# Kernel tuning notes

Hardware: AMD Instinct MI355X
Metric: run time of the kernel (lower is better)

## Reference

```python
"""Hybrid bidirectional encoder trunk (DEPTH layers), run on two request groups with shared weights.

Each layer: h = RMSNorm(x); one combined input projection of h is partitioned into three parallel
head groups: (A) a multi-scale centred pooling mixer (4 channel groups, windows 2/4/8/16),
(B) bidirectional grouped-query self-attention with per-head RMS-normalised q/k and 2-D axial rotary
positions on a GRID_W-wide token grid, swept in 128-query blocks, and (C) 4-head cross-attention into
256 memory tokens. Every group has its own SiLU gate path from the same projection. Gated group outputs
are concatenated, passed through one output projection, RMS-normalised (sandwich norm) and added to x.

Inputs:  x_prompt (BATCH, SEQ, D_MODEL), x_sample (DEC_BATCH, DEC_SEQ, D_MODEL),
         mem_prompt (BATCH, 256, D_MODEL), mem_sample (DEC_BATCH, 256, D_MODEL), per-layer stacked weights.
Outputs: (y_prompt (BATCH, SEQ, D_MODEL), y_sample (DEC_BATCH, DEC_SEQ, D_MODEL)).
"""
import jax, jax.numpy as jnp
from jax import lax
import numpy as np

D_MODEL = 1024
BATCH = 16
SEQ = 2048
DEPTH = 2
DEC_BATCH = 4
DEC_SEQ = 4096

GRID_W = 64
N_MEM = 256
HEAD_DIM = 64
N_HEADS = 8
N_KV_HEADS = 2
ATTN_W = N_HEADS * HEAD_DIM
KV_W = N_KV_HEADS * HEAD_DIM
POOL_W = 256
POOL_WINDOWS = (2, 4, 8, 16)
POOL_GROUP = POOL_W // len(POOL_WINDOWS)
N_XHEADS = 4
XATTN_W = N_XHEADS * HEAD_DIM
MIX_W = POOL_W + ATTN_W + XATTN_W
IN_W = 2 * POOL_W + 2 * ATTN_W + 2 * KV_W + 2 * XATTN_W
Q_BLOCK = 128
ROPE_THETA = 10000.0
ROPE_PAIRS = HEAD_DIM // 4
EPS = 1e-6


def rms_norm(x, g):
    xf = x.astype(jnp.float32)
    y = xf * lax.rsqrt(jnp.mean(xf * xf, axis=-1, keepdims=True) + EPS)
    return (y * g.astype(jnp.float32)).astype(x.dtype)


def axial_rope(T):
    rows = T // GRID_W
    row = jnp.repeat(jnp.arange(rows), GRID_W).astype(jnp.float32)
    col = jnp.tile(jnp.arange(GRID_W), rows).astype(jnp.float32)
    freqs = ROPE_THETA ** (-jnp.arange(ROPE_PAIRS, dtype=jnp.float32) / ROPE_PAIRS)
    ang = jnp.stack([row[:, None] * freqs, col[:, None] * freqs], axis=1)
    return jnp.cos(ang), jnp.sin(ang)


def apply_rope(x, cos, sin):
    B, T, H, D = x.shape
    xr = x.astype(jnp.float32).reshape(B, T, H, 2, 2, ROPE_PAIRS)
    a, b = xr[..., 0, :], xr[..., 1, :]
    c, s = cos[None, :, None], sin[None, :, None]
    out = jnp.stack([a * c - b * s, b * c + a * s], axis=-2)
    return out.reshape(B, T, H, D).astype(x.dtype)


def multiscale_pool(u, pool_w, pool_scale):
    B, T, _ = u.shape
    uf = u.astype(jnp.float32)
    cs = jnp.concatenate([jnp.zeros((B, 1, POOL_W), jnp.float32), jnp.cumsum(uf, axis=1)], axis=1)
    t = jnp.arange(T)
    outs = []
    for g, w in enumerate(POOL_WINDOWS):
        lo = jnp.clip(t - w // 2, 0, T)
        hi = jnp.clip(t + w - w // 2, 0, T)
        sl = slice(g * POOL_GROUP, (g + 1) * POOL_GROUP)
        csg = cs[:, :, sl]
        cnt = (hi - lo).astype(jnp.float32)[None, :, None]
        mean = (jnp.take(csg, hi, axis=1) - jnp.take(csg, lo, axis=1)) / cnt
        d = (mean - uf[:, :, sl]).astype(u.dtype)
        outs.append(jnp.einsum('btc,cd->btd', d, pool_w[g]))
    return jnp.concatenate(outs, axis=-1) * pool_scale


def block_self_attention(q, k, v):
    B, T, H, D = q.shape
    G = H // N_KV_HEADS
    nb = T // Q_BLOCK
    qb = q.reshape(B, nb, Q_BLOCK, N_KV_HEADS, G, D).transpose(1, 0, 2, 3, 4, 5)
    scale = D ** -0.5

    def one_block(qblk):
        s = jnp.einsum('bqkgd,bskd->bkgqs', qblk, k, preferred_element_type=jnp.float32) * scale
        p = jax.nn.softmax(s, axis=-1)
        return jnp.einsum('bkgqs,bskd->bqkgd', p.astype(v.dtype), v)

    o = lax.map(one_block, qb)
    return o.transpose(1, 0, 2, 3, 4, 5).reshape(B, T, H * D)


def memory_attention(q, k, v):
    B, T, XH, D = q.shape
    s = jnp.einsum('bthd,bmhd->bhtm', q, k, preferred_element_type=jnp.float32) * (D ** -0.5)
    p = jax.nn.softmax(s, axis=-1)
    return jnp.einsum('bhtm,bmhd->bthd', p.astype(v.dtype), v).reshape(B, T, XH * D)


SPLITS = [int(i) for i in np.cumsum([POOL_W, POOL_W, ATTN_W, KV_W, KV_W, ATTN_W, XATTN_W])]


def hybrid_layer(x, mem, cos, sin, norm_pre, norm_post, w_in, pool_w, pool_scale,
                 q_norm, k_norm, mem_norm, w_mem_kv, w_out):
    B, T, _ = x.shape
    h = rms_norm(x, norm_pre)
    z = jnp.einsum('btd,de->bte', h, w_in)
    u_pool, g_pool, q, k, v, g_attn, q_x, g_x = jnp.split(z, SPLITS, axis=-1)

    pool_out = multiscale_pool(u_pool, pool_w, pool_scale) * jax.nn.silu(g_pool)

    q = apply_rope(rms_norm(q.reshape(B, T, N_HEADS, HEAD_DIM), q_norm), cos, sin)
    k = apply_rope(rms_norm(k.reshape(B, T, N_KV_HEADS, HEAD_DIM), k_norm), cos, sin)
    v = v.reshape(B, T, N_KV_HEADS, HEAD_DIM)
    attn_out = block_self_attention(q, k, v) * jax.nn.silu(g_attn)

    mh = rms_norm(mem, mem_norm)
    kv_m = jnp.einsum('bmd,de->bme', mh, w_mem_kv)
    k_m, v_m = jnp.split(kv_m, [XATTN_W], axis=-1)
    M = mem.shape[1]
    x_out = memory_attention(q_x.reshape(B, T, N_XHEADS, HEAD_DIM),
                             k_m.reshape(B, M, N_XHEADS, HEAD_DIM),
                             v_m.reshape(B, M, N_XHEADS, HEAD_DIM)) * jax.nn.silu(g_x)

    mix = jnp.concatenate([pool_out, attn_out, x_out], axis=-1)
    y = jnp.einsum('bte,ed->btd', mix, w_out)
    return x + rms_norm(y, norm_post)


def run_trunk(x, mem, norm_pre, norm_post, w_in, pool_w, pool_scale,
              q_norm, k_norm, mem_norm, w_mem_kv, w_out):
    cos, sin = axial_rope(x.shape[1])
    for l in range(DEPTH):
        x = hybrid_layer(x, mem, cos, sin, norm_pre[l], norm_post[l], w_in[l], pool_w[l], pool_scale[l],
                         q_norm[l], k_norm[l], mem_norm[l], w_mem_kv[l], w_out[l])
    return x


def setup_inputs(seed: int = 0) -> dict:
    key = jax.random.key(seed)
    ks = jax.random.split(key, 16)
    f32 = jnp.float32

    def gain(k, shape):
        return 1.0 + 0.02 * jax.random.normal(k, shape, f32)

    return {
        "x_prompt": jax.random.normal(ks[0], (BATCH, SEQ, D_MODEL), f32),
        "x_sample": jax.random.normal(ks[1], (DEC_BATCH, DEC_SEQ, D_MODEL), f32),
        "mem_prompt": jax.random.normal(ks[2], (BATCH, N_MEM, D_MODEL), f32),
        "mem_sample": jax.random.normal(ks[3], (DEC_BATCH, N_MEM, D_MODEL), f32),
        "norm_pre": gain(ks[4], (DEPTH, D_MODEL)),
        "norm_post": gain(ks[5], (DEPTH, D_MODEL)),
        "w_in": jax.random.normal(ks[6], (DEPTH, D_MODEL, IN_W), f32) * D_MODEL ** -0.5,
        "pool_w": jax.random.normal(ks[7], (DEPTH, len(POOL_WINDOWS), POOL_GROUP, POOL_GROUP), f32) * POOL_GROUP ** -0.5,
        "pool_scale": 1.0 + 0.1 * jax.random.normal(ks[8], (DEPTH, POOL_W), f32),
        "q_norm": gain(ks[9], (DEPTH, HEAD_DIM)),
        "k_norm": gain(ks[10], (DEPTH, HEAD_DIM)),
        "mem_norm": gain(ks[11], (DEPTH, D_MODEL)),
        "w_mem_kv": jax.random.normal(ks[12], (DEPTH, D_MODEL, 2 * XATTN_W), f32) * D_MODEL ** -0.5,
        "w_out": jax.random.normal(ks[13], (DEPTH, MIX_W, D_MODEL), f32) * MIX_W ** -0.5,
    }


def reference(x_prompt, x_sample, mem_prompt, mem_sample, norm_pre, norm_post, w_in, pool_w, pool_scale,
              q_norm, k_norm, mem_norm, w_mem_kv, w_out):
    y_prompt = run_trunk(x_prompt, mem_prompt, norm_pre, norm_post, w_in, pool_w, pool_scale,
                         q_norm, k_norm, mem_norm, w_mem_kv, w_out)
    y_sample = run_trunk(x_sample, mem_sample, norm_pre, norm_post, w_in, pool_w, pool_scale,
                         q_norm, k_norm, mem_norm, w_mem_kv, w_out)
    return (y_prompt, y_sample)
```

## Files before the change

### kernel.hip

```cpp
#include <hip/hip_runtime.h>
#include <hip/hip_cooperative_groups.h>
#include <stdint.h>
#include <cstdio>
namespace cg = cooperative_groups;

typedef unsigned short bf16_t;
typedef short bf16x8 __attribute__((ext_vector_type(8)));
typedef float f32x4 __attribute__((ext_vector_type(4)));
typedef float f32x16 __attribute__((ext_vector_type(16)));
typedef unsigned u32x4 __attribute__((ext_vector_type(4)));
typedef unsigned u32x2 __attribute__((ext_vector_type(2)));
typedef __bf16 bf16x2_t __attribute__((ext_vector_type(2)));
typedef float f32x2_t __attribute__((ext_vector_type(2)));
#define DI __device__ __forceinline__

constexpr int NTOK = 49152;
constexpr int NPROMPT = 32768;
constexpr int DM = 1024;
constexpr int INW = 2304;
constexpr int NMEMTOK = 5120;
constexpr int DEPTH = 2;
constexpr float EPS = 1e-6f;
constexpr float L2E = 1.4426950408889634f;

// ... 132 lines not shown
          _Pragma("unroll") for (int i = 0; i < TI; ++i) tf[i] = *(const bf16x8*)(smem + (CUR) + b_base + i * 2048 + fr_off); \
          _Pragma("unroll") for (int ti = 0; ti < TI; ++ti) { \
              _Pragma("unroll") for (int fi = 0; fi < 4; ++fi) acc[fi][ti] = mfma16(wf[fi], tf[ti], acc[fi][ti]); \
              if (DO_ST) { if (ti < 4) *(u32x4*)(smem + (NXT) + st_off + ti * 8192) = ra[ti]; else *(u32x4*)(smem + (NXT) + 32768 + st_off + (ti - 4) * 8192) = rb[ti - 4]; } \
              __builtin_amdgcn_sched_barrier(0); } } \
        { bf16x8 wf[4], tf[TI]; \
          _Pragma("unroll") for (int i = 0; i < 4; ++i) wf[i] = *(const bf16x8*)(smem + (CUR) + a_base + i * 2048 + (fr_off ^ 64)); \
          _Pragma("unroll") for (int i = 0; i < TI; ++i) tf[i] = *(const bf16x8*)(smem + (CUR) + b_base + i * 2048 + (fr_off ^ 64)); \
          _Pragma("unroll") for (int ti = 0; ti < TI; ++ti) { \
              _Pragma("unroll") for (int fi = 0; fi < 4; ++fi) acc[fi][ti] = mfma16(wf[fi], tf[ti], acc[fi][ti]); \
              if (DO_LD) { if (ti < 4) ra[ti] = GA(ti, KTL); else rb[ti - 4] = GB(ti - 4, KTL); } \
              __builtin_amdgcn_sched_barrier(0); } } }
    G_LOAD(0);
    G_STORE(0);
    G_LOAD(1);
    lds_barrier();
    for (int kt = 0; kt < 14; kt += 2) {
        G_STEP(0, 65536, kt + 2, true, true);
        lds_barrier();
        G_STEP(65536, 0, kt + 3, true, true);
        lds_barrier();
    }
    G_STEP(0, 65536, 0, true, false);
    lds_barrier();
    G_STEP(65536, 0, 0, false, false);
    lds_barrier();
#undef G_LOAD
#undef G_STORE
#undef G_STEP
#undef GA
#undef GB

    const int cb = n0 + wn * 64;
    const int tokb = m0 + wm * 128 + r16;
    if (MODE == 1) {
#pragma unroll
        for (int ti = 0; ti < TI; ++ti) {
            bf16_t* rowp = e.C + (size_t)(tokb + ti * 16) * 1024 + cb + 4 * q4;
#pragma unroll
            for (int fi = 0; fi < 4; ++fi) {
                u32x2 o; o.x = pk_bf16(acc[fi][ti][0], acc[fi][ti][1]); o.y = pk_bf16(acc[fi][ti][2], acc[fi][ti][3]);
                *(u32x2*)(rowp + fi * 16) = o;
            }
        }
    } else if (MODE == 2) {
        if (cb < 256) {
#pragma unroll
            for (int ti = 0; ti < TI; ++ti) {
                bf16_t* rowp = e.C + (size_t)(tokb + ti * 16) * 256 + cb + 4 * q4;
#pragma unroll
                for (int fi = 0; fi < 4; ++fi) {
                    u32x2 o; o.x = pk_bf16(acc[fi][ti][0], acc[fi][ti][1]); o.y = pk_bf16(acc[fi][ti][2], acc[fi][ti][3]);
                    *(u32x2*)(rowp + fi * 16) = o;
                }
            }
        } else {
            const int hx = (cb - 256) >> 6;
#pragma unroll
            for (int ti = 0; ti < TI; ++ti) {
                const int mt = tokb + ti * 16, b = mt >> 8, m = mt & 255;
                bf16_t* bp = e.VT + ((size_t)(b * 4 + hx) * 64) * 256 + m;
#pragma unroll
                for (int fi = 0; fi < 4; ++fi)
#pragma unroll
                    for (int i = 0; i < 4; ++i) bp[(size_t)(fi * 16 + 4 * q4 + i) * 256] = (bf16_t)(pk_bf16(acc[fi][ti][i], 0.f) & 0xffffu);
            }
        }
    } else {
        if (cb >= 512 && cb < 1152) {
            const bool isq = cb < 1024;
            const float* gn = isq ? e.qn : e.kn;
            const float osc = isq ? 0.125f : 1.0f;
            f32x4 g[4];
#pragma unroll
            for (int fi = 0; fi < 4; ++fi) g[fi] = *(const f32x4*)(gn + fi * 16 + 4 * q4);
#pragma unroll
            for (int ti = 0; ti < TI; ++ti) {
                const int tok = tokb + ti * 16;
                float ss = 0.f;
#pragma unroll
                for (int fi = 0; fi < 4; ++fi)
#pragma unroll
                    for (int i = 0; i < 4; ++i) ss += acc[fi][ti][i] * acc[fi][ti][i];
                ss += __shfl_xor(ss, 16); ss += __shfl_xor(ss, 32);
                const float rinv = rsqrtf(ss * (1.0f / 64.0f) + EPS);
                const int t = (tok < NPROMPT) ? (tok & 2047) : (tok & 4095);
                const int rowi = t >> 6, coli = t & 63;
                const f32x4* rt = (const f32x4*)(e.rope + (rowi * 16 + 4 * q4) * 2);
                const f32x4* ct = (const f32x4*)(e.rope + (coli * 16 + 4 * q4) * 2);
                const f32x4 r01 = rt[0], r23 = rt[1], c01 = ct[0], c23 = ct[1];
                const float rc[4] = {r01[0], r01[2], r23[0], r23[2]}, rs[4] = {r01[1], r01[3], r23[1], r23[3]};
                const float cc[4] = {c01[0], c01[2], c23[0], c23[2]}, cs[4] = {c01[1], c01[3], c23[1], c23[3]};
                float o[4][4];
#pragma unroll
                for (int i = 0; i < 4; ++i) {
                    const float a0 = acc[0][ti][i] * rinv * g[0][i], b0 = acc[1][ti][i] * rinv * g[1][i];
                    const float a1 = acc[2][ti][i] * rinv * g[2][i], b1 = acc[3][ti][i] * rinv * g[3][i];
                    o[0][i] = (a0 * rc[i] - b0 * rs[i]) * osc; o[1][i] = (b0 * rc[i] + a0 * rs[i]) * osc;
                    o[2][i] = (a1 * cc[i] - b1 * cs[i]) * osc; o[3][i] = (b1 * cc[i] + a1 * cs[i]) * osc;
                }
                bf16_t* rowp = e.C + (size_t)tok * INW + cb + 4 * q4;
#pragma unroll
                for (int fi = 0; fi < 4; ++fi) {
                    u32x2 w; w.x = pk_bf16(o[fi][0], o[fi][1]); w.y = pk_bf16(o[fi][2], o[fi][3]);
                    *(u32x2*)(rowp + fi * 16) = w;
                }
            }
        } else if (cb >= 1152 && cb < 1280) {
            const int kvh = (cb - 1152) >> 6;
#pragma unroll
            for (int ti = 0; ti < TI; ++ti) {
                const int tok = tokb + ti * 16;
                bf16_t* bp; size_t T;
                if (tok < NPROMPT) { const int b = tok >> 11, t = tok & 2047; T = 2048; bp = e.VT + ((size_t)(b * 2 + kvh) * 64) * 2048 + t; }
                else { const int b = (tok - NPROMPT) >> 12, t = tok & 4095; T = 4096; bp = e.VT + (size_t)NPROMPT * 128 + ((size_t)(b * 2 + kvh) * 64) * 4096 + t; }
#pragma unroll
                for (int fi = 0; fi < 4; ++fi)
#pragma unroll
                    for (int i = 0; i < 4; ++i) bp[(size_t)(fi * 16 + 4 * q4 + i) * T] = (bf16_t)(pk_bf16(acc[fi][ti][i], 0.f) & 0xffffu);
            }
        } else {
            const int kind = (cb < 256) ? 0 : ((cb >= 1792 && cb < 2048) ? 2 : 1);
#pragma unroll
            for (int ti = 0; ti < TI; ++ti) {
                bf16_t* rowp = e.C + (size_t)(tokb + ti * 16) * INW + cb + 4 * q4;
#pragma unroll
                for (int fi = 0; fi < 4; ++fi) {
                    float v[4];
#pragma unroll
                    for (int i = 0; i < 4; ++i) { const float x = acc[fi][ti][i]; v[i] = (kind == 0) ? x : ((kind == 2) ? x * 0.125f : silu_f(x)); }
                    u32x2 o; o.x = pk_bf16(v[0], v[1]); o.y = pk_bf16(v[2], v[3]);
                    *(u32x2*)(rowp + fi * 16) = o;
                }
            }
        }
    }
}

#define SB_() __builtin_amdgcn_sched_barrier(0)
#define KFRAG(KS, KB) (*(const bf16x8*)(kp + (KB) * 4096 + k_off + ((((KS) * 2 + h) ^ kswz) << 4)))
#define VFRAG(KK, DB) (*(const bf16x8*)(vp + (DB) * 4096 + v_off + ((((KK) * 2 + h) ^ vswz) << 4)))
#define EXP4(S, I0) { _Pragma("unroll") for (int i_ = (I0); i_ < (I0) + 4; ++i_) { S[i_] = __builtin_amdgcn_exp2f(S[i_] * L2E - mb); rs += S[i_]; } }
#define EXP4F(S, I0) { f32x2_t a_ = {S[(I0)], S[(I0) + 1]}, b_ = {S[(I0) + 2], S[(I0) + 3]}; \
        a_ = a_ * (f32x2_t){L2E, L2E} - (f32x2_t){mb, mb}; b_ = b_ * (f32x2_t){L2E, L2E} - (f32x2_t){mb, mb}; \
        S[(I0)] = __builtin_amdgcn_exp2f(a_.x); S[(I0) + 1] = __builtin_amdgcn_exp2f(a_.y); S[(I0) + 2] = __builtin_amdgcn_exp2f(b_.x); S[(I0) + 3] = __builtin_amdgcn_exp2f(b_.y); \
        rs2 += (f32x2_t){S[(I0)], S[(I0) + 1]} + (f32x2_t){S[(I0) + 2], S[(I0) + 3]}; }
#define EXPQ(S, I0) { if (FIXM) EXP4F(S, I0) else EXP4(S, I0) }
#define PACK8(S, I0) ({ u32x4 t_; t_.x = pk_bf16(S[(I0)], S[(I0) + 1]); t_.y = pk_bf16(S[(I0) + 2], S[(I0) + 3]); t_.z = pk_bf16(S[(I0) + 4], S[(I0) + 5]); t_.w = pk_bf16(S[(I0) + 6], S[(I0) + 7]); __builtin_bit_cast(bf16x8, t_); })
DI float max8(const f32x16& s, int i0, float mx) {
    mx = fmaxf(fmaxf(mx, s[i0]), s[i0 + 1]); mx = fmaxf(fmaxf(mx, s[i0 + 2]), s[i0 + 3]);
    mx = fmaxf(fmaxf(mx, s[i0 + 4]), s[i0 + 5]); mx = fmaxf(fmaxf(mx, s[i0 + 6]), s[i0 + 7]);
    return mx;
}
template <bool DO_PV, bool DO_QK, bool FIXM>
DI void attn_step(f32x16& s0, f32x16& s1, f32x16& n0, f32x16& n1, const bf16x8 (&pp)[4], bf16x8 (&pc)[4],
                  f32x16& o0, f32x16& o1, float& m, float& lsum, const bf16x8 (&qf)[4],
                  const unsigned char* kp, const unsigned char* vp, int k_off, int kswz, int v_off, int vswz, int h) {
    bf16x8 va0, vb0, va1, vb1, va2, vb2, va3, vb3, ka0, kb0, ka1, kb1, ka2, kb2, ka3, kb3;
    if (DO_PV) { va0 = VFRAG(0, 0); vb0 = VFRAG(0, 1); va1 = VFRAG(1, 0); vb1 = VFRAG(1, 1); }
    float mx = s0[0];
    if (DO_PV) o0 = mfma32(va0, pp[0], o0);
    if (!FIXM) mx = max8(s0, 0, mx);
    SB_();
    if (DO_PV) { o1 = mfma32(vb0, pp[0], o1); va2 = VFRAG(2, 0); vb2 = VFRAG(2, 1); }
    if (!FIXM) mx = max8(s0, 8, mx);
    SB_();
    if (DO_PV) { o0 = mfma32(va1, pp[1], o0); va3 = VFRAG(3, 0); vb3 = VFRAG(3, 1); }
    if (!FIXM) mx = max8(s1, 0, mx);
    SB_();
    if (DO_PV) o1 = mfma32(vb1, pp[1], o1);
    bool need = false; float alpha = 1.0f;
    if (!FIXM) {
        mx = max8(s1, 8, mx);
        mx = xhalf_max(mx);
        need = mx > m + 5.5f;
        const float mnew = need ? mx : m;
        alpha = __builtin_amdgcn_exp2f((m - mnew) * L2E);
        m = mnew;
    }
    const float mb = m * L2E;
    float rs = 0.f; f32x2_t rs2 = {0.f, 0.f};
    SB_();
    if (DO_PV) o0 = mfma32(va2, pp[2], o0);
    if (DO_QK) { ka0 = KFRAG(0, 0); kb0 = KFRAG(0, 1); }
    EXPQ(s0, 0);
    SB_();
    if (DO_PV) o1 = mfma32(vb2, pp[2], o1);
    if (DO_QK) { ka1 = KFRAG(1, 0); kb1 = KFRAG(1, 1); }
    EXPQ(s0, 4);
    SB_();
    if (DO_PV) o0 = mfma32(va3, pp[3], o0);
    EXPQ(s0, 8);
    SB_();
    if (DO_PV) o1 = mfma32(vb3, pp[3], o1);
    EXPQ(s0, 12);
    SB_();
    if (DO_QK) { n0 = mfma32(ka0, qf[0], (f32x16){0.f, 0.f, 0.f, 0.f, 0.f, 0.f, 0.f, 0.f, 0.f, 0.f, 0.f, 0.f, 0.f, 0.f, 0.f, 0.f}); ka2 = KFRAG(2, 0); kb2 = KFRAG(2, 1); }
    EXPQ(s1, 0);
    SB_();
    if (DO_QK) { n1 = mfma32(kb0, qf[0], (f32x16){0.f, 0.f, 0.f, 0.f, 0.f, 0.f, 0.f, 0.f, 0.f, 0.f, 0.f, 0.f, 0.f, 0.f, 0.f, 0.f}); ka3 = KFRAG(3, 0); kb3 = KFRAG(3, 1); }
    EXPQ(s1, 4);
    SB_();
    if (DO_QK) n0 = mfma32(ka1, qf[1], n0);
    EXPQ(s1, 8);
    SB_();
    if (DO_QK) n1 = mfma32(kb1, qf[1], n1);
    EXPQ(s1, 12);
    SB_();
    if (DO_QK) n0 = mfma32(ka2, qf[2], n0);
    pc[0] = PACK8(s0, 0);
    SB_();
    if (DO_QK) n1 = mfma32(kb2, qf[2], n1);
    pc[1] = PACK8(s0, 8);
    SB_();
    if (DO_QK) n0 = mfma32(ka3, qf[3], n0);
    pc[2] = PACK8(s1, 0);
    SB_();
    if (DO_QK) n1 = mfma32(kb3, qf[3], n1);
    pc[3] = PACK8(s1, 8);
    if (FIXM) lsum += rs2.x + rs2.y; else lsum = lsum * alpha + rs;
    SB_();
    if (!FIXM) {
        if (__builtin_amdgcn_ballot_w64(need)) {
#pragma unroll
            for (int i = 0; i < 16; ++i) { o0[i] *= alpha; o1[i] *= alpha; }
        }
    }
}

template <bool FIXM>
DI void attn_item(const bf16_t* __restrict__ Q, int ldq, const bf16_t* __restrict__ K, int ldk, const bf16_t* __restrict__ VT, int ldv,
                  int nkeys, bf16_t* __restrict__ O, const bf16_t* __restrict__ G, unsigned char* smem, float mfix) {
    const int tid = opaque_tid(), lane = tid & 63, wave = tid >> 6;
    const int r = lane & 31, h = lane >> 5;
    bf16x8 qf[4];
    {
        const bf16_t* qp = Q + (size_t)(wave * 32 + r) * ldq + h * 8;
#pragma unroll
        for (int ks = 0; ks < 4; ++ks) qf[ks] = *(const bf16x8*)(qp + ks * 16);
    }
    const int lrow = tid >> 3, lc = tid & 7;
    const bf16_t* Kg = K + (size_t)lrow * ldk + lc * 8;
    const bf16_t* Vg = VT + (size_t)lrow * ldv + lc * 8;
    const int st_off = lrow * 128 + ((lc ^ ((lrow >> 1) & 7)) << 4);
    const int pr = (r & ~12) | ((r & 4) << 1) | ((r & 8) >> 1);
    const int kswz = (pr >> 1) & 7, vswz = (r >> 1) & 7;
    const int k_off = pr * 128, v_off = r * 128;
    const int nt = nkeys >> 6;

    f32x16 o0, o1, sa0, sa1, sb0, sb1;
#pragma unroll
    for (int i = 0; i < 16; ++i) { o0[i] = 0.f; o1[i] = 0.f; }
    float m = FIXM ? mfix : -1e30f, lsum = 0.f;
    bf16x8 pa[4], pb[4];

    u32x4 rk, rv;
#define A_LOAD(U) { const int kt_ = ((U) + 2 < nt) ? (U) + 2 : nt - 1; rk = *(const u32x4*)(Kg + (size_t)(kt_ * 64) * ldk); rv = *(const u32x4*)(Vg + (U) * 64); }
#define A_STORE(OFF) { *(u32x4*)(smem + (OFF) + st_off) = rk; *(u32x4*)(smem + (OFF) + 8192 + st_off) = rv; }
    rk = *(const u32x4*)(Kg); rv = *(const u32x4*)(Kg + (size_t)64 * ldk);
    __syncthreads();
    A_STORE(16384);
    A_LOAD(0);
    A_STORE(0);
    A_LOAD(1);
    lds_barrier();
    {
        const unsigned char* kp = smem + 16384;
        sa0 = mfma32(KFRAG(0, 0), qf[0], (f32x16){0.f, 0.f, 0.f, 0.f, 0.f, 0.f, 0.f, 0.f, 0.f, 0.f, 0.f, 0.f, 0.f, 0.f, 0.f, 0.f});
        sa1 = mfma32(KFRAG(0, 1), qf[0], (f32x16){0.f, 0.f, 0.f, 0.f, 0.f, 0.f, 0.f, 0.f, 0.f, 0.f, 0.f, 0.f, 0.f, 0.f, 0.f, 0.f});
#pragma unroll
        for (int ks = 1; ks < 4; ++ks) { sa0 = mfma32(KFRAG(ks, 0), qf[ks], sa0); sa1 = mfma32(KFRAG(ks, 1), qf[ks], sa1); }
    }
    attn_step<false, true, FIXM>(sa0, sa1, sb0, sb1, pb, pa, o0, o1, m, lsum, qf, smem + 16384 + 8192, smem, k_off, kswz, v_off, vswz, h);
    lds_barrier();
    for (int t = 1; t < nt - 1; t += 2) {
        A_STORE(16384);
        A_LOAD(t + 1);
        SB_();
        attn_step<true, true, FIXM>(sb0, sb1, sa0, sa1, pa, pb, o0, o1, m, lsum, qf, smem, smem + 8192, k_off, kswz, v_off, vswz, h);
        lds_barrier();
        A_STORE(0);
        A_LOAD(t + 2);
        SB_();
        attn_step<true, true, FIXM>(sa0, sa1, sb0, sb1, pb, pa, o0, o1, m, lsum, qf, smem + 16384, smem + 16384 + 8192, k_off, kswz, v_off, vswz, h);
        lds_barrier();
    }
    A_STORE(16384);
    SB_();
    attn_step<true, false, FIXM>(sb0, sb1, sa0, sa1, pa, pb, o0, o1, m, lsum, qf, smem, smem + 8192, k_off, kswz, v_off, vswz, h);
    lds_barrier();
    {
        const unsigned char* vp = smem + 16384 + 8192;
#pragma unroll
        for (int kk = 0; kk < 4; ++kk) { o0 = mfma32(VFRAG(kk, 0), pb[kk], o0); o1 = mfma32(VFRAG(kk, 1), pb[kk], o1); }
    }
#undef A_LOAD
#undef A_STORE
    const float lt = lsum + __shfl_xor(lsum, 32);
    const float inv = 1.0f / lt;
    const bf16_t* gp = G + (size_t)(wave * 32 + r) * INW + 4 * h;
    bf16_t* op = O + (size_t)(wave * 32 + r) * 1024 + 4 * h;
#pragma unroll
    for (int gq = 0; gq < 4; ++gq) {
        {
            const u32x2 gg = *(const u32x2*)(gp + 8 * gq);
            u32x2 w;
            w.x = pk_bf16(o0[4 * gq] * inv * bflo(gg.x), o0[4 * gq + 1] * inv * bfhi(gg.x));
            w.y = pk_bf16(o0[4 * gq + 2] * inv * bflo(gg.y), o0[4 * gq + 3] * inv * bfhi(gg.y));
            *(u32x2*)(op + 8 * gq) = w;
        }
        {
            const u32x2 gg = *(const u32x2*)(gp + 32 + 8 * gq);
            u32x2 w;
            w.x = pk_bf16(o1[4 * gq] * inv * bflo(gg.x), o1[4 * gq + 1] * inv * bfhi(gg.x));
            w.y = pk_bf16(o1[4 * gq + 2] * inv * bflo(gg.y), o1[4 * gq + 3] * inv * bfhi(gg.y));
            *(u32x2*)(op + 32 + 8 * gq) = w;
        }
    }
}

DI void pool_item(const bf16_t* __restrict__ Z, const bf16_t* __restrict__ PWT, const float* __restrict__ pscale, bf16_t* __restrict__ MIX,
                  int tokg0, unsigned char* smem) {
    const int tid = opaque_tid(), lane = tid & 63, wave = tid >> 6;
    const int T = (tokg0 < NPROMPT) ? 2048 : 4096;
    const int t0 = tokg0 & (T - 1);
    constexpr int RS = 528;
    __syncthreads();
    for (int id = tid; id < 80 * 32; id += 512) {
        const int rr = id >> 5, c = id & 31;
        const int t = t0 - 8 + rr;
        u32x4 v = (u32x4){0u, 0u, 0u, 0u};
        if (t >= 0 && t < T) v = *(const u32x4*)(Z + (size_t)(tokg0 - 8 + rr) * INW + c * 8);
        *(u32x4*)(smem + rr * RS + c * 16) = v;
    }
    __syncthreads();
    const int g = wave & 3, half = 1 << g;
    const int r16 = lane & 15, q4 = lane >> 4;
    const bf16_t* pw = PWT + (size_t)g * 4096 + r16 * 64 + q4 * 8;
    {
        const int th = wave >> 2;
        bf16x8 df[2][2];
#pragma unroll
        for (int t2 = 0; t2 < 2; ++t2)
#pragma unroll
            for (int ks = 0; ks < 2; ++ks) {
                const int tl = (th * 2 + t2) * 16 + r16, t = t0 + tl;
                const int lo = max(t - half, 0), hi = min(t + half, T);
                const float icnt = 1.0f / (float)(hi - lo);
                float s[8];
#pragma unroll
                for (int j = 0; j < 8; ++j) s[j] = 0.f;
                const unsigned char* bp = smem + (tl + 8 - half) * RS + (g * 64 + ks * 32 + q4 * 8) * 2;
                for (int j = 0; j < 2 * half; ++j) {
                    const u32x4 v = *(const u32x4*)(bp + j * RS);
                    s[0] += bflo(v.x); s[1] += bfhi(v.x); s[2] += bflo(v.y); s[3] += bfhi(v.y);
                    s[4] += bflo(v.z); s[5] += bfhi(v.z); s[6] += bflo(v.w); s[7] += bfhi(v.w);
                }
                const u32x4 c = *(const u32x4*)(bp + half * RS);
                u32x4 o;
                o.x = pk_bf16(s[0] * icnt - bflo(c.x), s[1] * icnt - bfhi(c.x));
                o.y = pk_bf16(s[2] * icnt - bflo(c.y), s[3] * icnt - bfhi(c.y));
                o.z = pk_bf16(s[4] * icnt - bflo(c.z), s[5] * icnt - bfhi(c.z));
                o.w = pk_bf16(s[6] * icnt - bflo(c.w), s[7] * icnt - bfhi(c.w));
                df[t2][ks] = __builtin_bit_cast(bf16x8, o);
            }
        f32x4 acc[4][2];
#pragma unroll
        for (int i = 0; i < 4; ++i)
#pragma unroll
            for (int j = 0; j < 2; ++j) acc[i][j] = (f32x4){0.f, 0.f, 0.f, 0.f};
#pragma unroll
        for (int fi = 0; fi < 4; ++fi)
#pragma unroll
            for (int ks = 0; ks < 2; ++ks) {
                const bf16x8 wf = *(const bf16x8*)(pw + fi * 16 * 64 + ks * 32);
#pragma unroll
                for (int t2 = 0; t2 < 2; ++t2) acc[fi][t2] = mfma16(wf, df[t2][ks], acc[fi][t2]);
            }
#pragma unroll
        for (int t2 = 0; t2 < 2; ++t2) {
            const size_t tok = (size_t)tokg0 + (th * 2 + t2) * 16 + r16;
#pragma unroll
            for (int fi = 0; fi < 4; ++fi) {
                const int n = g * 64 + fi * 16 + 4 * q4;
                const f32x4 ps = *(const f32x4*)(pscale + n);
                const u32x2 gg = *(const u32x2*)(Z + tok * INW + 256 + n);
                u32x2 w;
                w.x = pk_bf16(acc[fi][t2][0] * ps[0] * bflo(gg.x), acc[fi][t2][1] * ps[1] * bfhi(gg.x));
                w.y = pk_bf16(acc[fi][t2][2] * ps[2] * bflo(gg.y), acc[fi][t2][3] * ps[3] * bfhi(gg.y));
                *(u32x2*)(MIX + tok * 1024 + n) = w;
            }
        }
    }
}

DI void post_row(const float* __restrict__ xsrc, bf16_t* __restrict__ yh, const float* __restrict__ gpost, const float* __restrict__ gpre_next,
                 float* __restrict__ xdst, bool last, int lane) {
    u32x4 yv[2]; f32x4 xv[4];
#pragma unroll
    for (int j = 0; j < 2; ++j) yv[j] = *(const u32x4*)(yh + j * 512 + lane * 8);
#pragma unroll
    for (int j = 0; j < 2; ++j) { xv[2 * j] = *(const f32x4*)(xsrc + j * 512 + lane * 8); xv[2 * j + 1] = *(const f32x4*)(xsrc + j * 512 + lane * 8 + 4); }
    float y[16];
#pragma unroll
    for (int j = 0; j < 2; ++j) {
        y[8 * j + 0] = bflo(yv[j].x); y[8 * j + 1] = bfhi(yv[j].x); y[8 * j + 2] = bflo(yv[j].y); y[8 * j + 3] = bfhi(yv[j].y);
        y[8 * j + 4] = bflo(yv[j].z); y[8 * j + 5] = bfhi(yv[j].z); y[8 * j + 6] = bflo(yv[j].w); y[8 * j + 7] = bfhi(yv[j].w);
    }
    float ss = 0.f;
#pragma unroll
    for (int i = 0; i < 16; ++i) ss += y[i] * y[i];
    ss = wave_sum(ss);
    const float r = rsqrtf(ss * (1.0f / 1024.0f) + EPS);
    float xn[16]; float ss2 = 0.f;
#pragma unroll
    for (int j = 0; j < 2; ++j) {
        const f32x4 g0 = *(const f32x4*)(gpost + j * 512 + lane * 8), g1 = *(const f32x4*)(gpost + j * 512 + lane * 8 + 4);
#pragma unroll
        for (int i = 0; i < 4; ++i) {
            xn[8 * j + i] = xv[2 * j][i] + y[8 * j + i] * r * g0[i];
            xn[8 * j + 4 + i] = xv[2 * j + 1][i] + y[8 * j + 4 + i] * r * g1[i];
        }
    }
#pragma unroll
    for (int i = 0; i < 16; ++i) ss2 += xn[i] * xn[i];
#pragma unroll
    for (int j = 0; j < 2; ++j) {
        *(f32x4*)(xdst + j * 512 + lane * 8) = (f32x4){xn[8 * j], xn[8 * j + 1], xn[8 * j + 2], xn[8 * j + 3]};
        *(f32x4*)(xdst + j * 512 + lane * 8 + 4) = (f32x4){xn[8 * j + 4], xn[8 * j + 5], xn[8 * j + 6], xn[8 * j + 7]};
    }
    if (!last) {
        ss2 = wave_sum(ss2);
        const float r2 = rsqrtf(ss2 * (1.0f / 1024.0f) + EPS);
#pragma unroll
        for (int j = 0; j < 2; ++j) {
            const f32x4 g0 = *(const f32x4*)(gpre_next + j * 512 + lane * 8), g1 = *(const f32x4*)(gpre_next + j * 512 + lane * 8 + 4);
            u32x4 o;
            o.x = pk_bf16(xn[8 * j] * r2 * g0[0], xn[8 * j + 1] * r2 * g0[1]);
            o.y = pk_bf16(xn[8 * j + 2] * r2 * g0[2], xn[8 * j + 3] * r2 * g0[3]);
            o.z = pk_bf16(xn[8 * j + 4] * r2 * g1[0], xn[8 * j + 5] * r2 * g1[1]);
            o.w = pk_bf16(xn[8 * j + 6] * r2 * g1[2], xn[8 * j + 7] * r2 * g1[3]);
            *(u32x4*)(yh + j * 512 + lane * 8) = o;
        }
    }
}

#define XB_TMO      128
#define XB_XCNT(j)  (256  + 64 * (j))
#define XB_XSUB(j)  (1280 + 64 * (j))
#define XB_XGEN(j)  (2304 + 64 * (j))
#define XB_TOP      3328
#define XB_TOPGEN   3392
#define XCD_BAR_WORDS 3456
#define XB_SPIN_CAP (1u << 18)
#define LAS __attribute__((address_space(3)))
DI unsigned xb_ld(unsigned* p)              { return __hip_atomic_load(p, __ATOMIC_RELAXED, __HIP_MEMORY_SCOPE_AGENT); }
DI unsigned xb_add(unsigned* p, unsigned v) { return __hip_atomic_fetch_add(p, v, __ATOMIC_RELAXED, __HIP_MEMORY_SCOPE_AGENT); }
DI unsigned xb_xcc_id() { return (unsigned)__builtin_amdgcn_s_getreg((3 << 11) | 20) & 0xFu; }
#define XB_SPIN(cond, bar) do { unsigned _sp = 0; while (cond) { __builtin_amdgcn_s_sleep(1); \
    if ((++_sp & 255u) == 0u) { if (xb_ld(&(bar)[XB_TMO])) break; if (_sp > XB_SPIN_CAP) { atomicAdd(&(bar)[XB_TMO], 1u); break; } } } } while (0)
struct XcdBarrier { unsigned* bar; unsigned x; volatile LAS unsigned* st; };
DI XcdBarrier xcd_barrier_post(unsigned* bar, volatile LAS unsigned* st) {
    XcdBarrier b; b.bar = bar; b.x = xb_xcc_id(); b.st = st;
    if (threadIdx.x == 0) (void)xb_add(&bar[XB_XCNT(b.x)], 1u);
    return b;
}
DI void xcd_barrier_complete(unsigned* bar, unsigned x, unsigned& nloc, unsigned& nx) {
    const unsigned G = gridDim.x * gridDim.y * gridDim.z;
    unsigned sum, cnt, mine, sp = 0u;
    for (;;) {
        sum = 0u; cnt = 0u; mine = 0u;
#pragma unroll
        for (unsigned j = 0; j < 16; ++j) { const unsigned c = xb_ld(&bar[XB_XCNT(j)]); sum += c; cnt += (c > 0u) ? 1u : 0u; mine = (j == x) ? c : mine; }
        if (sum == G) break;
        __builtin_amdgcn_s_sleep(1);
        if ((++sp & 255u) == 0u) { if (xb_ld(&bar[XB_TMO])) break; if (sp > XB_SPIN_CAP) { atomicAdd(&bar[XB_TMO], 1u); break; } }
    }
    nloc = mine > 0u ? mine : 1u; nx = cnt > 0u ? cnt : 1u;
}
DI void xcd_barrier(const XcdBarrier& b) {
    asm volatile("s_waitcnt vmcnt(0)" ::: "memory");
    __syncthreads();
    if (threadIdx.x == 0) {
        unsigned* bar = b.bar;
        __builtin_amdgcn_s_waitcnt(0);
        unsigned nloc = b.st[0], nx = b.st[1];
        if (nloc == 0u) { xcd_barrier_complete(bar, b.x, nloc, nx); b.st[0] = nloc; b.st[1] = nx; }
        const unsigned old = xb_add(&bar[XB_XSUB(b.x)], 1u);
        const unsigned gen = old / nloc;
        if (old + 1u == (gen + 1u) * nloc) {
            __builtin_amdgcn_fence(__ATOMIC_RELEASE, "agent");
            asm volatile("s_waitcnt vmcnt(0)" ::: "memory");
            const unsigned og = xb_add(&bar[XB_TOP], 1u);
            const unsigned tg = og / nx;
            if (og + 1u == (tg + 1u) * nx) xb_add(&bar[XB_TOPGEN], 1u);
            else XB_SPIN(xb_ld(&bar[XB_TOPGEN]) == tg, bar);
            __builtin_amdgcn_fence(__ATOMIC_ACQUIRE, "agent");
            xb_add(&bar[XB_XGEN(b.x)], 1u);
            asm volatile("s_waitcnt vmcnt(0)" ::: "memory");
        } else {
            XB_SPIN(xb_ld(&bar[XB_XGEN(b.x)]) == gen, bar);
            __builtin_amdgcn_fence(__ATOMIC_ACQUIRE, "agent");
            asm volatile("s_waitcnt vmcnt(0)" ::: "memory");
        }
    }
    __syncthreads();
}

__global__ void __launch_bounds__(512, 2) fwd_megakernel(Params p) {
    __shared__ __attribute__((aligned(16))) unsigned char smem[131072];
    __shared__ uint4 xb_words;
    cg::grid_group grid = cg::this_grid();
    const int nb = gridDim.x, bid = blockIdx.x;
    if (threadIdx.x == 0) xb_words = make_uint4(0u, 0u, 0u, 0u);
    __syncthreads();
    XcdBarrier xb = xcd_barrier_post((unsigned*)(p.ws + OFF_BAR), (volatile LAS unsigned*)&xb_words);
    if (p.phase_end > 1000) grid.sync();
    for (int ph = p.phase_begin; ph < p.phase_end; ++ph) {
        const int tid = opaque_tid(), lane = tid & 63, wave = tid >> 6;
        unsigned char* ws = p.ws;
        bf16_t* H = (bf16_t*)(ws + OFF_H);
        bf16_t* Z = (bf16_t*)(ws + OFF_Z);
        bf16_t* VT = (bf16_t*)(ws + OFF_VT);
        bf16_t* MIX = (bf16_t*)(ws + OFF_MIX);
        bf16_t* WIN = (bf16_t*)(ws + OFF_WIN);
        bf16_t* WOUT = (bf16_t*)(ws + OFF_WOUT);
        bf16_t* WMEM = (bf16_t*)(ws + OFF_WMEM);
        bf16_t* PW = (bf16_t*)(ws + OFF_PW);
        bf16_t* MH = (bf16_t*)(ws + OFF_MH);
        bf16_t* KM = (bf16_t*)(ws + OFF_KM);
        bf16_t* VMT = (bf16_t*)(ws + OFF_VMT);
        float* ROPE = (float*)(ws + OFF_ROPE);
        if (ph == 0) {
            for (int i = bid; i < 1928; i += nb) {
                if (i < 1152) { const int l = i / 576, j = i % 576, kt = j / 36, ntile = j % 36;
                    transpose_tile(p.w_in + (size_t)l * DM * INW, INW, WIN + (size_t)l * INW * DM, DM, kt * 64, ntile * 64, smem);
                } else if (i < 1664) { const int ii = i - 1152, l = ii / 256, j = ii % 256, kt = j / 16, ntile = j % 16;
                    transpose_tile(p.w_out + (size_t)l * DM * DM, DM, WOUT + (size_t)l * DM * DM, DM, kt * 64, ntile * 64, smem);
                } else if (i < 1920) { const int ii = i - 1664, l = ii / 128, j = ii % 128, kt = j / 8, ntile = j % 8;
                    transpose_tile(p.w_mem_kv + (size_t)l * DM * 512, 512, WMEM + (size_t)l * 512 * DM, DM, kt * 64, ntile * 64, smem);
                } else { const int ii = i - 1920;
                    transpose_tile(p.pool_w + (size_t)ii * 4096, 64, PW + (size_t)ii * 4096, 64, 0, 0, smem);
                }
            }
            for (int i = bid * 8 + wave; i < NTOK + 2 * NMEMTOK; i += nb * 8) {
                if (i < NTOK) {
                    const float* src = (i < NPROMPT) ? p.x_prompt + (size_t)i * DM : p.x_sample + (size_t)(i - NPROMPT) * DM;
                    rms_row_f32(src, p.norm_pre, H + (size_t)i * DM, lane);
                } else {
                    const int ii = i - NTOK, l = ii / NMEMTOK, mt = ii % NMEMTOK;
                    const float* src = (mt < 4096) ? p.mem_prompt + (size_t)mt * DM : p.mem_sample + (size_t)(mt - 4096) * DM;
                    rms_row_f32(src, p.mem_norm + l * DM, MH + ((size_t)l * NMEMTOK + mt) * DM, lane);
                }
            }
            for (int i = bid * 512 + tid; i < 1024; i += nb * 512) rope_entry(i, ROPE);
        } else {
            const int l = (ph - 1) >> 2, sub = (ph - 1) & 3;
            if (sub == 0) {
                EpiArgs e; e.C = Z; e.VT = VT; e.qn = p.q_norm + l * 64; e.kn = p.k_norm + l * 64; e.rope = ROPE;
                const bf16_t* Wl = WIN + (size_t)l * INW * DM;
                EpiArgs e2; e2.C = KM + (size_t)l * NMEMTOK * 256; e2.VT = VMT + (size_t)l * NMEMTOK * 256; e2.qn = nullptr; e2.kn = nullptr; e2.rope = nullptr;
                const bf16_t* Wm = WMEM + (size_t)l * 512 * DM;
                const bf16_t* Am = MH + (size_t)l * NMEMTOK * DM;
                for (int i = bid; i < 1728 + 40; i += nb) {
                    if (i < 1728) {
                        const int j = i >> 3, mg = j / 72, rem = j % 72;
                        const int mt = (i & 7) * 24 + mg * 8 + (rem & 7), ntile = rem >> 3;
                        gemm_tile<0>(H, Wl, mt * 256, ntile * 256, e, smem);
                    } else {
                        const int j = i - 1728;
                        gemm_tile<2>(Am, Wm, (j >> 1) * 256, (j & 1) * 256, e2, smem);
                    }
                }
            } else if (sub == 1) {
                float gq = fabsf(p.q_norm[l * 64 + lane]), gk = fabsf(p.k_norm[l * 64 + lane]);
#pragma unroll
                for (int o = 1; o < 64; o <<= 1) { gq = fmaxf(gq, __shfl_xor(gq, o)); gk = fmaxf(gk, __shfl_xor(gk, o)); }
                const float mfix = 8.0f * gq * gk * 1.02f;
                const bool fixm = mfix < 20.0f;
                for (int i = bid; i < 3072; i += nb) {
                    if (i < 1536) {
                        int b, kvh, j, T; size_t tok0, vtb;
                        if (i < 512) { const int R = i >> 8, ip = i & 255, grp = ip & 7; j = R * 32 + (ip >> 3); b = grp >> 1; kvh = grp & 1; T = 4096;
                            tok0 = (size_t)NPROMPT + (size_t)b * 4096; vtb = (size_t)NPROMPT * 128 + ((size_t)(b * 2 + kvh) * 64) * 4096; }
                        else { const int ii = i - 512, R = ii >> 8, ip = ii & 255, grp = R * 8 + (ip & 7); j = ip >> 3; b = grp >> 1; kvh = grp & 1; T = 2048;
                            tok0 = (size_t)b * 2048; vtb = ((size_t)(b * 2 + kvh) * 64) * 2048; }
                        const int qblk = j >> 2, head = kvh * 4 + (j & 3);
                        const size_t q0 = tok0 + (size_t)qblk * 256;
                        if (fixm) attn_item<true>(Z + q0 * INW + 512 + head * 64, INW, Z + tok0 * INW + 1024 + kvh * 64, INW, VT + vtb, T, T,
                                  MIX + q0 * 1024 + 256 + head * 64, Z + q0 * INW + 1280 + head * 64, smem, mfix);
                        else attn_item<false>(Z + q0 * INW + 512 + head * 64, INW, Z + tok0 * INW + 1024 + kvh * 64, INW, VT + vtb, T, T,
                                  MIX + q0 * 1024 + 256 + head * 64, Z + q0 * INW + 1280 + head * 64, smem, 0.f);
                    } else if (i < 2304) {
                        const int ii = i - 1536, qb = ii >> 2, hx = ii & 3;
                        const size_t q0 = (size_t)qb * 256;
                        const int b = (q0 < NPROMPT) ? (int)(q0 >> 11) : 16 + (int)((q0 - NPROMPT) >> 12);
                        attn_item<false>(Z + q0 * INW + 1792 + hx * 64, INW, KM + ((size_t)l * NMEMTOK + (size_t)b * 256) * 256 + hx * 64, 256,
                                  VMT + (size_t)l * NMEMTOK * 256 + ((size_t)(b * 4 + hx) * 64) * 256, 256, 256,
                                  MIX + q0 * 1024 + 768 + hx * 64, Z + q0 * INW + 2048 + hx * 64, smem, 0.f);
                    } else {
                        pool_item(Z, PW + (size_t)l * 4 * 4096, p.pool_scale + l * 256, MIX, (i - 2304) * 64, smem);
                    }
                }
            } else if (sub == 2) {
                EpiArgs e; e.C = H; e.VT = nullptr; e.qn = nullptr; e.kn = nullptr; e.rope = nullptr;
                const bf16_t* Wl = WOUT + (size_t)l * DM * DM;
                for (int i = bid; i < 768; i += nb) {
                    const int j = i >> 3, mg = j >> 5, rem = j & 31;
                    const int mt = (i & 7) * 24 + mg * 8 + (rem & 7), ntile = rem >> 3;
                    gemm_tile<1>(MIX, Wl, mt * 256, ntile * 256, e, smem);
                }
            } else {
                const bool last = (l == DEPTH - 1);
                for (int i = bid * 8 + wave; i < NTOK; i += nb * 8) {
                    const float* xs = (l == 0) ? ((i < NPROMPT) ? p.x_prompt + (size_t)i * DM : p.x_sample + (size_t)(i - NPROMPT) * DM) : p.out + (size_t)i * DM;
                    post_row(xs, H + (size_t)i * DM, p.norm_post + l * DM, p.norm_pre + (last ? l : l + 1) * DM, p.out + (size_t)i * DM, last, lane);
                }
            }
        }
        if (ph + 1 < p.phase_end) xcd_barrier(xb);
    }
}

extern "C" void kernel_launch(void* const* d_in, const int* in_sizes, int n_in, void* d_out, int out_size, void* d_ws, size_t ws_size,
                              hipStream_t stream) {
    static int grid_blocks = 0;
    if (!grid_blocks) {
        int dev = 0, cus = 0, per_cu = 0;
        hipGetDevice(&dev);
        hipDeviceGetAttribute(&cus, hipDeviceAttributeMultiprocessorCount, dev);
        hipOccupancyMaxActiveBlocksPerMultiprocessor(&per_cu, fwd_megakernel, 512, 0);
        if (per_cu > 1) per_cu = 1;
        if (per_cu < 1) per_cu = 1;
        grid_blocks = cus * per_cu;
    }
    Params p{};
    p.x_prompt = (const float*)d_in[0]; p.x_sample = (const float*)d_in[1]; p.mem_prompt = (const float*)d_in[2]; p.mem_sample = (const float*)d_in[3];
    p.norm_pre = (const float*)d_in[4]; p.norm_post = (const float*)d_in[5]; p.w_in = (const float*)d_in[6]; p.pool_w = (const float*)d_in[7];
    p.pool_scale = (const float*)d_in[8]; p.q_norm = (const float*)d_in[9]; p.k_norm = (const float*)d_in[10]; p.mem_norm = (const float*)d_in[11];
    p.w_mem_kv = (const float*)d_in[12]; p.w_out = (const float*)d_in[13];
    p.out = (float*)d_out; p.ws = (unsigned char*)d_ws;
    p.phase_begin = 0; p.phase_end = 1 + 4 * DEPTH;
    if (ws_size < WS_TOTAL) { fprintf(stderr, "workspace too small: %zu < %zu\n", ws_size, (size_t)WS_TOTAL); return; }
    hipMemsetAsync((unsigned char*)d_ws + OFF_BAR, 0, BAR_BYTES, stream);
    void* args[] = {&p};
    hipError_t e = hipLaunchCooperativeKernel((void*)fwd_megakernel, dim3(grid_blocks), dim3(512), args, 0, stream);
    if (e != hipSuccess) fprintf(stderr, "cooperative launch failed: %s (grid %d)\n", hipGetErrorString(e), grid_blocks);
}
```

Measured before the change: 1.900 ms.

## Specialize fixed-max attention step, add dedicated cross-attention item, prefetch gates

```diff
diff --git a/kernel.hip b/kernel.hip
--- a/kernel.hip
+++ b/kernel.hip
@@ -308,10 +308,41 @@
     mx = fmaxf(fmaxf(mx, s[i0 + 4]), s[i0 + 5]); mx = fmaxf(fmaxf(mx, s[i0 + 6]), s[i0 + 7]);
     return mx;
 }
+#define EXP2F(S, I0) { S[(I0)] = __builtin_amdgcn_exp2f(S[(I0)] * L2E - mb); S[(I0) + 1] = __builtin_amdgcn_exp2f(S[(I0) + 1] * L2E - mb); rs += S[(I0)] + S[(I0) + 1]; \
+        asm volatile("" : "+v"(S[(I0)]), "+v"(S[(I0) + 1]), "+v"(rs)); }
+#define PIN1(X) asm volatile("" : "+v"(X))
+template <bool DO_PV, bool DO_QK>
+DI void attn_step_fix(f32x16& s0, f32x16& s1, f32x16& n0, f32x16& n1, const bf16x8 (&pp)[4], bf16x8 (&pc)[4],
+                      f32x16& o0, f32x16& o1, const float m, float& lsum, const bf16x8 (&qf)[4],
+                      const unsigned char* kp, const unsigned char* vp, int k_off, int kswz, int v_off, int vswz, int h) {
+    bf16x8 va0, vb0, va1, vb1, va2, vb2, va3, vb3, ka0, kb0, ka1, kb1, ka2, kb2, ka3, kb3;
+    const float mb = m * L2E;
+    float rs = 0.f;
+    if (DO_PV) { va0 = VFRAG(0, 0); vb0 = VFRAG(0, 1); va1 = VFRAG(1, 0); vb1 = VFRAG(1, 1); }
+    EXP2F(s0, 0);  if (DO_PV) { o0 = mfma32(va0, pp[0], o0); va2 = VFRAG(2, 0); vb2 = VFRAG(2, 1); } SB_();
+    EXP2F(s0, 2);  if (DO_PV) { o1 = mfma32(vb0, pp[0], o1); va3 = VFRAG(3, 0); vb3 = VFRAG(3, 1); } SB_();
+    EXP2F(s0, 4);  if (DO_PV) { o0 = mfma32(va1, pp[1], o0); } if (DO_QK) { ka0 = KFRAG(0, 0); kb0 = KFRAG(0, 1); } SB_();
+    EXP2F(s0, 6);  if (DO_PV) { o1 = mfma32(vb1, pp[1], o1); } if (DO_QK) { ka1 = KFRAG(1, 0); kb1 = KFRAG(1, 1); } SB_();
+    EXP2F(s0, 8);  if (DO_PV) { o0 = mfma32(va2, pp[2], o0); } SB_();
+    EXP2F(s0, 10); if (DO_PV) { o1 = mfma32(vb2, pp[2], o1); } pc[0] = PACK8(s0, 0); PIN1(pc[0]); SB_();
+    EXP2F(s0, 12); if (DO_PV) { o0 = mfma32(va3, pp[3], o0); } SB_();
+    EXP2F(s0, 14); if (DO_PV) { o1 = mfma32(vb3, pp[3], o1); } SB_();
+    EXP2F(s1, 0);  if (DO_QK) { n0 = mfma32(ka0, qf[0], (f32x16){0.f, 0.f, 0.f, 0.f, 0.f, 0.f, 0.f, 0.f, 0.f, 0.f, 0.f, 0.f, 0.f, 0.f, 0.f, 0.f}); ka2 = KFRAG(2, 0); kb2 = KFRAG(2, 1); } pc[1] = PACK8(s0, 8); PIN1(pc[1]); SB_();
+    EXP2F(s1, 2);  if (DO_QK) { n1 = mfma32(kb0, qf[0], (f32x16){0.f, 0.f, 0.f, 0.f, 0.f, 0.f, 0.f, 0.f, 0.f, 0.f, 0.f, 0.f, 0.f, 0.f, 0.f, 0.f}); ka3 = KFRAG(3, 0); kb3 = KFRAG(3, 1); } SB_();
+    EXP2F(s1, 4);  if (DO_QK) { n0 = mfma32(ka1, qf[1], n0); } SB_();
+    EXP2F(s1, 6);  if (DO_QK) { n1 = mfma32(kb1, qf[1], n1); } SB_();
+    EXP2F(s1, 8);  if (DO_QK) { n0 = mfma32(ka2, qf[2], n0); } pc[2] = PACK8(s1, 0); PIN1(pc[2]); SB_();
+    EXP2F(s1, 10); if (DO_QK) { n1 = mfma32(kb2, qf[2], n1); } SB_();
+    EXP2F(s1, 12); if (DO_QK) { n0 = mfma32(ka3, qf[3], n0); } SB_();
+    EXP2F(s1, 14); if (DO_QK) { n1 = mfma32(kb3, qf[3], n1); } pc[3] = PACK8(s1, 8); PIN1(pc[3]);
+    lsum += rs;
+    SB_();
+}
 template <bool DO_PV, bool DO_QK, bool FIXM>
 DI void attn_step(f32x16& s0, f32x16& s1, f32x16& n0, f32x16& n1, const bf16x8 (&pp)[4], bf16x8 (&pc)[4],
                   f32x16& o0, f32x16& o1, float& m, float& lsum, const bf16x8 (&qf)[4],
                   const unsigned char* kp, const unsigned char* vp, int k_off, int kswz, int v_off, int vswz, int h) {
+    if (FIXM) { attn_step_fix<DO_PV, DO_QK>(s0, s1, n0, n1, pp, pc, o0, o1, m, lsum, qf, kp, vp, k_off, kswz, v_off, vswz, h); return; }
     bf16x8 va0, vb0, va1, vb1, va2, vb2, va3, vb3, ka0, kb0, ka1, kb1, ka2, kb2, ka3, kb3;
     if (DO_PV) { va0 = VFRAG(0, 0); vb0 = VFRAG(0, 1); va1 = VFRAG(1, 0); vb1 = VFRAG(1, 1); }
     float mx = s0[0];
@@ -442,6 +473,10 @@
         lds_barrier();
     }
     A_STORE(16384);
+    const bf16_t* gp = G + (size_t)(wave * 32 + r) * INW + 4 * h;
+    u32x2 gga[4], ggb[4];
+#pragma unroll
+    for (int gq = 0; gq < 4; ++gq) { gga[gq] = *(const u32x2*)(gp + 8 * gq); ggb[gq] = *(const u32x2*)(gp + 32 + 8 * gq); }
     SB_();
     attn_step<true, false, FIXM>(sb0, sb1, sa0, sa1, pa, pb, o0, o1, m, lsum, qf, smem, smem + 8192, k_off, kswz, v_off, vswz, h);
     lds_barrier();
@@ -454,19 +489,99 @@
 #undef A_STORE
     const float lt = lsum + __shfl_xor(lsum, 32);
     const float inv = 1.0f / lt;
-    const bf16_t* gp = G + (size_t)(wave * 32 + r) * INW + 4 * h;
     bf16_t* op = O + (size_t)(wave * 32 + r) * 1024 + 4 * h;
 #pragma unroll
     for (int gq = 0; gq < 4; ++gq) {
         {
-            const u32x2 gg = *(const u32x2*)(gp + 8 * gq);
+            const u32x2 gg = gga[gq];
             u32x2 w;
             w.x = pk_bf16(o0[4 * gq] * inv * bflo(gg.x), o0[4 * gq + 1] * inv * bfhi(gg.x));
             w.y = pk_bf16(o0[4 * gq + 2] * inv * bflo(gg.y), o0[4 * gq + 3] * inv * bfhi(gg.y));
             *(u32x2*)(op + 8 * gq) = w;
         }
         {
-            const u32x2 gg = *(const u32x2*)(gp + 32 + 8 * gq);
+            const u32x2 gg = ggb[gq];
+            u32x2 w;
+            w.x = pk_bf16(o1[4 * gq] * inv * bflo(gg.x), o1[4 * gq + 1] * inv * bfhi(gg.x));
+            w.y = pk_bf16(o1[4 * gq + 2] * inv * bflo(gg.y), o1[4 * gq + 3] * inv * bfhi(gg.y));
+            *(u32x2*)(op + 32 + 8 * gq) = w;
+        }
+    }
+}
+
+DI void cross_item(const bf16_t* __restrict__ Q, const bf16_t* __restrict__ K, const bf16_t* __restrict__ VT,
+                   bf16_t* __restrict__ O, const bf16_t* __restrict__ G, unsigned char* smem) {
+    const int tid = opaque_tid(), lane = tid & 63, wave = tid >> 6;
+    const int r = lane & 31, h = lane >> 5;
+    bf16x8 qf[4];
+    {
+        const bf16_t* qp = Q + (size_t)(wave * 32 + r) * INW + h * 8;
+#pragma unroll
+        for (int ks = 0; ks < 4; ++ks) qf[ks] = *(const bf16x8*)(qp + ks * 16);
+    }
+    const int lrow = tid >> 3, lc = tid & 7;
+    const int st_off = lrow * 128 + ((lc ^ ((lrow >> 1) & 7)) << 4);
+    {
+        u32x4 kk[4], vv[4];
+#pragma unroll
+        for (int i = 0; i < 4; ++i) { kk[i] = *(const u32x4*)(K + (size_t)(lrow + 64 * i) * 256 + lc * 8); vv[i] = *(const u32x4*)(VT + (size_t)lrow * 256 + (i * 8 + lc) * 8); }
+        __syncthreads();
+#pragma unroll
+        for (int i = 0; i < 4; ++i) { *(u32x4*)(smem + i * 16384 + st_off) = kk[i]; *(u32x4*)(smem + i * 16384 + 8192 + st_off) = vv[i]; }
+    }
+    const bf16_t* gp = G + (size_t)(wave * 32 + r) * INW + 4 * h;
+    u32x2 gga[4], ggb[4];
+#pragma unroll
+    for (int gq = 0; gq < 4; ++gq) { gga[gq] = *(const u32x2*)(gp + 8 * gq); ggb[gq] = *(const u32x2*)(gp + 32 + 8 * gq); }
+    __syncthreads();
+    const int pr = (r & ~12) | ((r & 4) << 1) | ((r & 8) >> 1);
+    const int kswz = (pr >> 1) & 7, vswz = (r >> 1) & 7;
+    const int k_off = pr * 128, v_off = r * 128;
+    f32x16 o0, o1;
+#pragma unroll
+    for (int i = 0; i < 16; ++i) { o0[i] = 0.f; o1[i] = 0.f; }
+    float m = -1e30f, lsum = 0.f;
+#pragma unroll 1
+    for (int kt = 0; kt < 4; ++kt) {
+        const unsigned char* kp = smem + kt * 16384;
+        const unsigned char* vp = kp + 8192;
+        f32x16 s0, s1;
+        s0 = mfma32(KFRAG(0, 0), qf[0], (f32x16){0.f, 0.f, 0.f, 0.f, 0.f, 0.f, 0.f, 0.f, 0.f, 0.f, 0.f, 0.f, 0.f, 0.f, 0.f, 0.f});
+        s1 = mfma32(KFRAG(0, 1), qf[0], (f32x16){0.f, 0.f, 0.f, 0.f, 0.f, 0.f, 0.f, 0.f, 0.f, 0.f, 0.f, 0.f, 0.f, 0.f, 0.f, 0.f});
+#pragma unroll
+        for (int ks = 1; ks < 4; ++ks) { s0 = mfma32(KFRAG(ks, 0), qf[ks], s0); s1 = mfma32(KFRAG(ks, 1), qf[ks], s1); }
+        float mx = s0[0];
+        mx = max8(s0, 0, mx); mx = max8(s0, 8, mx); mx = max8(s1, 0, mx); mx = max8(s1, 8, mx);
+        mx = xhalf_max(mx);
+        const float mnew = fmaxf(m, mx);
+        const float alpha = __builtin_amdgcn_exp2f((m - mnew) * L2E);
+        m = mnew;
+        const float mb = mnew * L2E;
+        float rs = 0.f;
+#pragma unroll
+        for (int i = 0; i < 16; ++i) { s0[i] = __builtin_amdgcn_exp2f(s0[i] * L2E - mb); s1[i] = __builtin_amdgcn_exp2f(s1[i] * L2E - mb); rs += s0[i] + s1[i]; }
+        lsum = lsum * alpha + rs;
+#pragma unroll
+        for (int i = 0; i < 16; ++i) { o0[i] *= alpha; o1[i] *= alpha; }
+        bf16x8 pf[4];
+        pf[0] = PACK8(s0, 0); pf[1] = PACK8(s0, 8); pf[2] = PACK8(s1, 0); pf[3] = PACK8(s1, 8);
+#pragma unroll
+        for (int kk2 = 0; kk2 < 4; ++kk2) { o0 = mfma32(VFRAG(kk2, 0), pf[kk2], o0); o1 = mfma32(VFRAG(kk2, 1), pf[kk2], o1); }
+    }
+    const float lt = lsum + __shfl_xor(lsum, 32);
+    const float inv = 1.0f / lt;
+    bf16_t* op = O + (size_t)(wave * 32 + r) * 1024 + 4 * h;
+#pragma unroll
+    for (int gq = 0; gq < 4; ++gq) {
+        {
+            const u32x2 gg = gga[gq];
+            u32x2 w;
+            w.x = pk_bf16(o0[4 * gq] * inv * bflo(gg.x), o0[4 * gq + 1] * inv * bfhi(gg.x));
+            w.y = pk_bf16(o0[4 * gq + 2] * inv * bflo(gg.y), o0[4 * gq + 3] * inv * bfhi(gg.y));
+            *(u32x2*)(op + 8 * gq) = w;
+        }
+        {
+            const u32x2 gg = ggb[gq];
             u32x2 w;
             w.x = pk_bf16(o1[4 * gq] * inv * bflo(gg.x), o1[4 * gq + 1] * inv * bfhi(gg.x));
             w.y = pk_bf16(o1[4 * gq + 2] * inv * bflo(gg.y), o1[4 * gq + 3] * inv * bfhi(gg.y));
@@ -751,9 +866,9 @@
                         const int ii = i - 1536, qb = ii >> 2, hx = ii & 3;
                         const size_t q0 = (size_t)qb * 256;
                         const int b = (q0 < NPROMPT) ? (int)(q0 >> 11) : 16 + (int)((q0 - NPROMPT) >> 12);
-                        attn_item<false>(Z + q0 * INW + 1792 + hx * 64, INW, KM + ((size_t)l * NMEMTOK + (size_t)b * 256) * 256 + hx * 64, 256,
-                                  VMT + (size_t)l * NMEMTOK * 256 + ((size_t)(b * 4 + hx) * 64) * 256, 256, 256,
-                                  MIX + q0 * 1024 + 768 + hx * 64, Z + q0 * INW + 2048 + hx * 64, smem, 0.f);
+cross_item(Z + q0 * INW + 1792 + hx * 64, KM + ((size_t)l * NMEMTOK + (size_t)b * 256) * 256 + hx * 64,
+                                   VMT + (size_t)l * NMEMTOK * 256 + ((size_t)(b * 4 + hx) * 64) * 256,
+                                   MIX + q0 * 1024 + 768 + hx * 64, Z + q0 * INW + 2048 + hx * 64, smem);
                     } else {
                         pool_item(Z, PW + (size_t)l * 4 * 4096, p.pool_scale + l * 256, MIX, (i - 2304) * 64, smem);
                     }
```

After: 1.857 ms. 1.02x faster.
